# Optimization experiments

Measured on AMD Instinct MI355X. Metric: run time of the kernel, lower is better.

Reference implementation:

```python
"""Interleaved hybrid decoder trunk: DEPTH pre-norm residual layers.
Layer i uses token mixer (i mod 4): A chunked causal gMLP spatial gating, B causal multi-scale pooling,
C Griffin RG-LRU recurrent block, D short gated convolution. Every layer is followed by a causal
conv-gated FFN. A final RMSNorm is applied at the end.
Input x: (BATCH, SEQ, D_MODEL) float32. Output: (BATCH, SEQ, D_MODEL).
"""
import jax, jax.numpy as jnp
from jax import lax

D_MODEL = 1024
BATCH = 8
SEQ = 4096
DEPTH = 4

N_MIXERS = 4
EPS = 1e-6
A_CHUNK = 128
A_WIDTH = 2048
A_GROUPS = 4
B_WIDTH = 1024
B_WINDOWS = (2, 4, 8, 16)
B_GROUPS = 4
C_WIDTH = 1024
C_HEADS = 4
C_CONV = 4
C_GATE_C = 8.0
D_WIDTH = 1024
D_CONV = 3
FFN_WIDTH = 2816
FFN_CONV = 3


def rms_norm(x, g):
    xf = x.astype(jnp.float32)
    y = xf * lax.rsqrt(jnp.mean(xf * xf, axis=-1, keepdims=True) + EPS)
    return (y * g.astype(jnp.float32)).astype(x.dtype)


def causal_dwconv(x, w):
    k_taps = w.shape[0]
    s = x.shape[1]
    xp = jnp.pad(x, ((0, 0), (k_taps - 1, 0), (0, 0)))
    y = xp[:, 0:s] * w[0]
    for k in range(1, k_taps):
        y = y + xp[:, k:k + s] * w[k]
    return y


def mixer_gmlp(h, w_in, b_in, v_norm_g, w_s, b_s, w_out):
    bsz, s, _ = h.shape
    z = jax.nn.gelu(h @ w_in + b_in)
    u, v = jnp.split(z, 2, axis=-1)
    v = rms_norm(v, v_norm_g)
    gw = A_WIDTH // A_GROUPS
    v = v.reshape(bsz, s // A_CHUNK, A_CHUNK, A_GROUPS, gw)
    mask = jnp.tril(jnp.ones((A_CHUNK, A_CHUNK), dtype=bool))
    ws = jnp.where(mask, w_s, jnp.zeros_like(w_s))
    v = jnp.einsum('gts,bcsgd->bctgd', ws, v) + b_s.T[:, :, None]
    v = v.reshape(bsz, s, A_WIDTH)
    return (u * v) @ w_out


def mixer_pool(h, w_in, w_grp, b_grp, scale, w_out):
    bsz, s, _ = h.shape
    z = h @ w_in
    gw = B_WIDTH // B_GROUPS
    zf = z.astype(jnp.float32)
    csum = jnp.pad(jnp.cumsum(zf, axis=1), ((0, 0), (1, 0), (0, 0)))
    pos = jnp.arange(s)
    pooled = []
    for gi, win in enumerate(B_WINDOWS):
        c = csum[..., gi * gw:(gi + 1) * gw]
        upper = c[:, 1:]
        lower = jnp.pad(c[:, :s + 1 - win], ((0, 0), (win - 1, 0), (0, 0)))
        cnt = jnp.minimum(pos + 1, win).astype(jnp.float32)
        pooled.append((upper - lower) / cnt[None, :, None])
    p = (jnp.concatenate(pooled, axis=-1) - zf).astype(z.dtype)
    p = p.reshape(bsz, s, B_GROUPS, gw)
    y = jnp.einsum('bsgd,gde->bsge', p, w_grp) + b_grp
    y = y.reshape(bsz, s, B_WIDTH) * scale
    return y @ w_out


def mixer_rglru(h, w_in, b_in, conv_w, conv_b, w_a, b_a, w_i, b_i, lam, w_out):
    bsz, s, _ = h.shape
    z = h @ w_in + b_in
    gate, xr = jnp.split(z, 2, axis=-1)
    gate = jax.nn.gelu(gate)
    xr = causal_dwconv(xr, conv_w) + conv_b
    hw = C_WIDTH // C_HEADS
    xh = xr.reshape(bsz, s, C_HEADS, hw)
    r = jax.nn.sigmoid(jnp.einsum('bshd,hde->bshe', xh, w_a) + b_a).reshape(bsz, s, C_WIDTH)
    ig = jax.nn.sigmoid(jnp.einsum('bshd,hde->bshe', xh, w_i) + b_i).reshape(bsz, s, C_WIDTH)
    log_a = (-C_GATE_C * r.astype(jnp.float32)) * jax.nn.softplus(-lam.astype(jnp.float32))
    a = jnp.exp(log_a)
    mult = jnp.sqrt(-jnp.expm1(2.0 * log_a))
    bterm = mult * (ig * xr).astype(jnp.float32)

    def combine(left, right):
        a1, b1 = left
        a2, b2 = right
        return a1 * a2, a2 * b1 + b2

    _, hs = lax.associative_scan(combine, (a, bterm), axis=1)
    y = hs.astype(h.dtype) * gate
    return y @ w_out


def mixer_shortconv(h, w_in, conv_w, w_out):
    z = h @ w_in
    b_gate, c_gate, xv = jnp.split(z, 3, axis=-1)
    y = b_gate * causal_dwconv(c_gate * xv, conv_w)
    return y @ w_out


def conv_ffn(h, w_up, conv_w, conv_b, w_down):
    z = causal_dwconv(h @ w_up, conv_w) + conv_b
    g, v = jnp.split(z, 2, axis=-1)
    return (jax.nn.silu(g) * v) @ w_down


def setup_inputs(seed: int = 0) -> dict:
    key = jax.random.key(seed)
    keys = iter(jax.random.split(key, 64))
    n_a, n_b, n_c, n_d = (len(range(m, DEPTH, N_MIXERS)) for m in range(N_MIXERS))
    d = D_MODEL

    def nrm(shape, scale):
        return scale * jax.random.normal(next(keys), shape, jnp.float32)

    def gain(shape):
        return 1.0 + nrm(shape, 0.02)

    inp = {}
    inp["x"] = nrm((BATCH, SEQ, d), 1.0)
    inp["a_norm_g"] = gain((n_a, d))
    inp["a_w_in"] = nrm((n_a, d, 2 * A_WIDTH), d ** -0.5)
    inp["a_b_in"] = nrm((n_a, 2 * A_WIDTH), 0.02)
    inp["a_v_norm_g"] = gain((n_a, A_WIDTH))
    inp["a_w_s"] = nrm((n_a, A_GROUPS, A_CHUNK, A_CHUNK), A_CHUNK ** -0.5)
    inp["a_b_s"] = 1.0 + nrm((n_a, A_GROUPS, A_CHUNK), 0.1)
    inp["a_w_out"] = nrm((n_a, A_WIDTH, d), 0.5 * A_WIDTH ** -0.5)
    gwb = B_WIDTH // B_GROUPS
    inp["b_norm_g"] = gain((n_b, d))
    inp["b_w_in"] = nrm((n_b, d, B_WIDTH), d ** -0.5)
    inp["b_w_grp"] = nrm((n_b, B_GROUPS, gwb, gwb), gwb ** -0.5)
    inp["b_b_grp"] = nrm((n_b, B_GROUPS, gwb), 0.02)
    inp["b_scale"] = 1.0 + nrm((n_b, B_WIDTH), 0.1)
    inp["b_w_out"] = nrm((n_b, B_WIDTH, d), 0.5 * B_WIDTH ** -0.5)
    hwc = C_WIDTH // C_HEADS
    inp["c_norm_g"] = gain((n_c, d))
    inp["c_w_in"] = nrm((n_c, d, 2 * C_WIDTH), d ** -0.5)
    inp["c_b_in"] = nrm((n_c, 2 * C_WIDTH), 0.02)
    inp["c_conv_w"] = nrm((n_c, C_CONV, C_WIDTH), C_CONV ** -0.5)
    inp["c_conv_b"] = nrm((n_c, C_WIDTH), 0.02)
    inp["c_w_a"] = nrm((n_c, C_HEADS, hwc, hwc), hwc ** -0.5)
    inp["c_b_a"] = nrm((n_c, C_HEADS, hwc), 0.02)
    inp["c_w_i"] = nrm((n_c, C_HEADS, hwc, hwc), hwc ** -0.5)
    inp["c_b_i"] = nrm((n_c, C_HEADS, hwc), 0.02)
    u = jax.random.uniform(next(keys), (n_c, C_WIDTH), jnp.float32, minval=0.9, maxval=0.999)
    sgm = u ** (1.0 / C_GATE_C)
    inp["c_lambda"] = jnp.log(sgm) - jnp.log1p(-sgm)
    inp["c_w_out"] = nrm((n_c, C_WIDTH, d), C_WIDTH ** -0.5)
    inp["d_norm_g"] = gain((n_d, d))
    inp["d_w_in"] = nrm((n_d, d, 3 * D_WIDTH), d ** -0.5)
    inp["d_conv_w"] = nrm((n_d, D_CONV, D_WIDTH), D_CONV ** -0.5)
    inp["d_w_out"] = nrm((n_d, D_WIDTH, d), 0.5 * D_WIDTH ** -0.5)
    inp["ffn_norm_g"] = gain((DEPTH, d))
    inp["ffn_w_up"] = nrm((DEPTH, d, 2 * FFN_WIDTH), d ** -0.5)
    inp["ffn_conv_w"] = nrm((DEPTH, FFN_CONV, 2 * FFN_WIDTH), FFN_CONV ** -0.5)
    inp["ffn_conv_b"] = nrm((DEPTH, 2 * FFN_WIDTH), 0.02)
    inp["ffn_w_down"] = nrm((DEPTH, FFN_WIDTH, d), FFN_WIDTH ** -0.5)
    inp["final_norm_g"] = gain((d,))
    return inp


def reference(x,
              a_norm_g, a_w_in, a_b_in, a_v_norm_g, a_w_s, a_b_s, a_w_out,
              b_norm_g, b_w_in, b_w_grp, b_b_grp, b_scale, b_w_out,
              c_norm_g, c_w_in, c_b_in, c_conv_w, c_conv_b, c_w_a, c_b_a, c_w_i, c_b_i, c_lambda, c_w_out,
              d_norm_g, d_w_in, d_conv_w, d_w_out,
              ffn_norm_g, ffn_w_up, ffn_conv_w, ffn_conv_b, ffn_w_down,
              final_norm_g):
    for layer in range(DEPTH):
        m, j = layer % N_MIXERS, layer // N_MIXERS
        if m == 0:
            x = x + mixer_gmlp(rms_norm(x, a_norm_g[j]), a_w_in[j], a_b_in[j], a_v_norm_g[j],
                               a_w_s[j], a_b_s[j], a_w_out[j])
        elif m == 1:
            x = x + mixer_pool(rms_norm(x, b_norm_g[j]), b_w_in[j], b_w_grp[j], b_b_grp[j],
                               b_scale[j], b_w_out[j])
        elif m == 2:
            x = x + mixer_rglru(rms_norm(x, c_norm_g[j]), c_w_in[j], c_b_in[j], c_conv_w[j], c_conv_b[j],
                                c_w_a[j], c_b_a[j], c_w_i[j], c_b_i[j], c_lambda[j], c_w_out[j])
        else:
            x = x + mixer_shortconv(rms_norm(x, d_norm_g[j]), d_w_in[j], d_conv_w[j], d_w_out[j])
        x = x + conv_ffn(rms_norm(x, ffn_norm_g[layer]), ffn_w_up[layer], ffn_conv_w[layer],
                         ffn_conv_b[layer], ffn_w_down[layer])
    return rms_norm(x, final_norm_g)
```

## Files before the change

### kernel.hip

```cpp
#include <hip/hip_runtime.h>
#include <hip/hip_cooperative_groups.h>
#include <cstdio>
#include <cstdint>
namespace cg = cooperative_groups;

#define LAS __attribute__((address_space(3)))
typedef unsigned short bf16_t;
typedef short bf16x8 __attribute__((ext_vector_type(8)));
typedef float f32x4 __attribute__((ext_vector_type(4)));
typedef unsigned u32x4 __attribute__((ext_vector_type(4)));
typedef unsigned u32x2 __attribute__((ext_vector_type(2)));
typedef float f32x2v __attribute__((ext_vector_type(2)));

constexpr int M = 32768, D = 1024, SEQ = 4096;
constexpr int FFW = 2816;
constexpr float EPS = 1e-6f;
constexpr int NTHREADS = 512;
#ifndef FFN_WGM
#define FFN_WGM 4
#endif
constexpr int LDS_BYTES = 147456;
constexpr size_t MiB = 1u << 20;

constexpr size_t WS_SS = 0;
// ... 94 lines not shown
    u32x4 zv[16 + WIN - 1];
    if (rb > 0) {
#pragma unroll
        for (int i = 0; i < WIN - 1; ++i) zv[i] = *(const u32x4*)(zb + (ptrdiff_t)(i - (WIN - 1)) * D); }
#pragma unroll
    for (int i = 0; i < 16; ++i) zv[WIN - 1 + i] = *(const u32x4*)(zb + (size_t)i * D);
    float S[8];
#pragma unroll
    for (int j = 0; j < 8; ++j) S[j] = 0.f;
    if (rb > 0) {
#pragma unroll
        for (int i = 0; i < WIN - 1; ++i) { float z[8]; unpack8(zv[i], z);
#pragma unroll
            for (int j = 0; j < 8; ++j) S[j] += z[j]; } }
#pragma unroll
    for (int r = 0; r < 16; ++r) { float z[8], o[8]; unpack8(zv[WIN - 1 + r], z);
        const float inv = (rb > 0 || r + 1 >= WIN) ? (1.0f / (float)WIN) : (1.0f / (float)(r + 1));
#pragma unroll
        for (int j = 0; j < 8; ++j) { S[j] += z[j]; o[j] = S[j] * inv - z[j]; }
        *(u32x4*)(yb + (size_t)r * D) = pack8(o);
        if (rb > 0 || r + 1 >= WIN) { float zo[8]; unpack8(zv[r], zo);
#pragma unroll
            for (int j = 0; j < 8; ++j) S[j] -= zo[j]; } }
}

namespace pg8 {
constexpr int BM = 256, BK = 64, HALF = 128, HTB = HALF * BK * 2, STAGE_BYTES = 8 * HTB, NXCD = 8, WGM = 8;
__device__ __forceinline__ int lds_byte(int r, int c) { const int st = (r >> 4) * 2 + (c >> 5), rr = r & 15, cc = c & 31, ob = rr * 64 + cc * 2; return st * 1024 + (ob ^ (((ob >> 9) & 1) << 5)); }
__device__ __forceinline__ void stage_rc(int b, int& R, int& C) { const int st = b / 1024, sb = b % 1024, swz = sb ^ (((sb >> 9) & 1) << 5); R = (st >> 1) * 16 + swz / 64; C = (st & 1) * 32 + (swz % 64) / 2; }
__device__ __forceinline__ int perm32(int rho) { const int n = rho >> 4, i = rho & 15; return 8 * (i >> 2) + 4 * n + (i & 3); }

struct Unit { int pm, pn; };
struct Gemm { const bf16_t* A; const bf16_t* Bt; int lda, K, nM, nN, ashift, astep; };

struct StaticOrder {
    int nM, nN, nwg, G, c, wgm;
    __device__ void init(int nM_, int nN_, int G_, int c_, int wgm_ = WGM) { nM = nM_; nN = nN_; nwg = nM * nN; G = G_; c = c_; wgm = wgm_; }
    __device__ bool next(int i, Unit& u) const {
        const long L = (long)i * G + c; if (L >= nwg) return false;
        int wgid = (int)L; { const int q = nwg / NXCD, r = nwg % NXCD, xcd = wgid % NXCD, off = wgid / NXCD; wgid = (xcd < r ? xcd * (q + 1) : r * (q + 1) + (xcd - r) * q) + off; }
        const int nig = wgm * nN, gid = wgid / nig, fm = gid * wgm, gsz = (nM - fm) < wgm ? (nM - fm) : wgm;
        u.pm = fm + ((wgid % nig) % gsz); u.pn = (wgid % nig) / gsz; return true;
    }
};

template <class Epi>
__device__ __forceinline__ void gemm_phase(LAS unsigned char* lds, const Gemm g, const StaticOrder& S, const Epi& E, const int tid) {
    const int wid = __builtin_amdgcn_readfirstlane(tid >> 6), lane = tid & 63, wr = wid >> 2, wc = wid & 3, fr = lane & 15, fq = lane >> 4;
    int K = g.K, lda = g.lda; asm volatile("" : "+s"(K), "+s"(lda));
    const int nt = K / BK;
    unsigned voffA[2], voffB[2];
#pragma unroll
    for (int i = 0; i < 2; ++i) { int R, C; stage_rc(tid * 16 + i * 8192, R, C); const int Rb = Epi::PERM ? ((R & ~31) + perm32(R & 31)) : R;
        voffA[i] = (unsigned)(R * lda + C) * 2u; voffB[i] = (unsigned)(Rb * K + C) * 2u; }
    const size_t kstep = (size_t)(BK * 2);
    const size_t hstepA = (size_t)HALF * lda * 2, hstepB = (size_t)HALF * K * 2;
    const size_t tstepA = 2 * hstepA, tstepB = 2 * hstepB;
    const unsigned ldsw = (unsigned)wid * 1024u;
    const int aoff = lds_byte(wr * 64 + fr, fq * 8), boff = lds_byte(wc * 32 + fr, fq * 8);
#define PG8_SA(b, h) (((b) * 2 + (h)) * HTB)
#define PG8_SB(b, h) ((4 + (b) * 2 + (h)) * HTB)
#define PG8_STAGE(bufoff, gbase, voff) do { _Pragma("unroll") for (int _i = 0; _i < 2; ++_i) \
        __builtin_amdgcn_global_load_lds((const unsigned*)((const char*)(gbase) + (voff)[_i]), (LAS unsigned*)(lds + (bufoff) + ldsw + _i * 8192), 16, 0, 0); } while (0)
#define PG8_LDA(dst, b, h) do { _Pragma("unroll") for (int m = 0; m < 4; ++m) _Pragma("unroll") for (int k = 0; k < 2; ++k) dst[m][k] = *(const LAS bf16x8*)(lds + PG8_SA(b, h) + aoff + m * 2048 + k * 1024); } while (0)
#define PG8_LDB(dst, b, h) do { _Pragma("unroll") for (int n = 0; n < 2; ++n) _Pragma("unroll") for (int k = 0; k < 2; ++k) dst[n][k] = *(const LAS bf16x8*)(lds + PG8_SB(b, h) + boff + n * 2048 + k * 1024); } while (0)
#define PG8_MMA(ai, bj, At, Bt) do { __builtin_amdgcn_s_setprio(1); _Pragma("unroll") for (int m = 0; m < 4; ++m) _Pragma("unroll") for (int n = 0; n < 2; ++n) _Pragma("unroll") for (int k = 0; k < 2; ++k) \
        acc[ai][bj][m][n] = __builtin_amdgcn_mfma_f32_16x16x32_bf16(Bt[n][k], At[m][k], acc[ai][bj][m][n], 0, 0, 0); __builtin_amdgcn_s_setprio(0); } while (0)
#define PG8_WAIT_V(n) asm volatile("s_waitcnt vmcnt(" #n ")" ::: "memory")
#define PG8_WAIT_L(n) asm volatile("s_waitcnt lgkmcnt(" #n ")" ::: "memory")
#define PG8_BAR __builtin_amdgcn_s_barrier()
#define PG8_SCHED __builtin_amdgcn_sched_barrier(0)
    Unit cur, nxt; int ui = 0;
    if (!S.next(0, cur)) return;
    f32x4 acc[2][2][4][2];
#pragma unroll
    for (int a = 0; a < 2; ++a)
#pragma unroll
        for (int b = 0; b < 2; ++b)
#pragma unroll
            for (int m = 0; m < 4; ++m)
#pragma unroll
                for (int n = 0; n < 2; ++n) acc[a][b][m][n] = (f32x4){0.f, 0.f, 0.f, 0.f};
    bf16x8 At[4][2], B0[2][2], B1[2][2];
    const char* cA = (const char*)g.A + (size_t)cur.pm * tstepA + (size_t)((cur.pn >> g.ashift) * g.astep) * 2; const char* cB = (const char*)g.Bt + (size_t)cur.pn * tstepB;
    PG8_STAGE(PG8_SB(0, 0), cB, voffB); PG8_STAGE(PG8_SB(0, 1), cB + hstepB, voffB); PG8_STAGE(PG8_SA(0, 0), cA, voffA); PG8_STAGE(PG8_SA(0, 1), cA + hstepA, voffA);
    if (wr == 1) PG8_BAR;
    PG8_WAIT_V(2); PG8_BAR;
    PG8_STAGE(PG8_SB(1, 0), cB + kstep, voffB); PG8_STAGE(PG8_SA(1, 0), cA + kstep, voffA); PG8_STAGE(PG8_SB(1, 1), cB + hstepB + kstep, voffB);
    PG8_WAIT_V(6); PG8_BAR;
    for (;;) {
        const bool has_next = S.next(ui + 1, nxt);
        const char* nA = has_next ? (const char*)g.A + (size_t)nxt.pm * tstepA + (size_t)((nxt.pn >> g.ashift) * g.astep) * 2 : cA; const char* nB = has_next ? (const char*)g.Bt + (size_t)nxt.pn * tstepB : cB;
        for (int t = 0; t < nt; t += 2) {
            const bool last = (t == nt - 2);
            const char* a1 = cA + (size_t)(t + 1) * kstep;
            const char* a2 = last ? nA : cA + (size_t)(t + 2) * kstep; const char* b2 = last ? nB : cB + (size_t)(t + 2) * kstep;
            const char* a3 = a2 + kstep; const char* b3 = b2 + kstep;
            PG8_LDB(B0, 0, 0); PG8_LDB(B1, 0, 1); PG8_SCHED; PG8_LDA(At, 0, 0); PG8_STAGE(PG8_SA(1, 1), a1 + hstepA, voffA);
            PG8_WAIT_V(8); PG8_WAIT_L(0); PG8_BAR; PG8_MMA(0, 0, At, B0); PG8_MMA(0, 1, At, B1); PG8_BAR; PG8_SCHED;
            PG8_LDA(At, 0, 1); PG8_STAGE(PG8_SB(0, 0), b2, voffB); PG8_STAGE(PG8_SB(0, 1), b2 + hstepB, voffB); PG8_STAGE(PG8_SA(0, 0), a2, voffA);
            PG8_WAIT_V(8); PG8_WAIT_L(0); PG8_BAR; PG8_MMA(1, 0, At, B0); PG8_MMA(1, 1, At, B1); PG8_BAR; PG8_SCHED;
            PG8_LDB(B0, 1, 0); PG8_LDB(B1, 1, 1); PG8_SCHED; PG8_LDA(At, 1, 0); PG8_STAGE(PG8_SA(0, 1), a2 + hstepA, voffA);
            PG8_WAIT_V(8); PG8_WAIT_L(0); PG8_BAR; PG8_MMA(0, 0, At, B0); PG8_MMA(0, 1, At, B1); PG8_BAR; PG8_SCHED;
            PG8_LDA(At, 1, 1); PG8_STAGE(PG8_SB(1, 0), b3, voffB); PG8_STAGE(PG8_SB(1, 1), b3 + hstepB, voffB); PG8_STAGE(PG8_SA(1, 0), a3, voffA);
            PG8_WAIT_V(8); PG8_WAIT_L(0); PG8_BAR; PG8_MMA(1, 0, At, B0); PG8_MMA(1, 1, At, B1); PG8_BAR; PG8_SCHED;
        }
        if (wr == 0) PG8_BAR;
        E(acc, cur, wr, wc, 0, 0);
        if (!has_next) break;
#pragma unroll
        for (int a = 0; a < 2; ++a)
#pragma unroll
            for (int b = 0; b < 2; ++b)
#pragma unroll
                for (int m = 0; m < 4; ++m)
#pragma unroll
                    for (int n = 0; n < 2; ++n) acc[a][b][m][n] = (f32x4){0.f, 0.f, 0.f, 0.f};
        cur = nxt; cA = nA; cB = nB; ++ui;
        if (wr == 1) PG8_BAR;
    }
    PG8_WAIT_V(0);
    PG8_BAR;
#undef PG8_SA
#undef PG8_SB
#undef PG8_STAGE
#undef PG8_LDA
#undef PG8_LDB
#undef PG8_MMA
#undef PG8_WAIT_V
#undef PG8_WAIT_L
#undef PG8_BAR
#undef PG8_SCHED
}


struct EpiZ {
    static constexpr bool PERM = true;
    bf16_t* O; int ldc; const float* bias; int split_cols; size_t split_stride; const float* ss; int act_pn; float* ssv; int ssv_pn0; LAS float* R;
    int post; const bf16_t* pin; bf16_t* pout; const float* pw; const float* pb;
    __device__ __forceinline__ void operator()(const f32x4 (&acc)[2][2][4][2], const Unit& u, int wr, int wc, int fr, int fq) const {
        { const int l_ = lane_id_hw(); fr = l_ & 15; fq = l_ >> 4; }
        if (ss) { if (*(volatile LAS int*)(R + 256) != u.pm) {
            const int wv = 4 * wr + wc; if (wv < 4) { const int r = wv * 64 + fq * 16 + fr; R[r] = rsqrtf(sum16(ss + (size_t)(u.pm * BM + r) * 16) * (1.0f / 1024.0f) + EPS); }
            asm volatile("s_waitcnt lgkmcnt(0)" ::: "memory"); __builtin_amdgcn_s_barrier(); asm volatile("" ::: "memory");
            if (wv == 0 && fq == 0 && fr == 0) *(volatile LAS int*)(R + 256) = u.pm; } }
        const int row0 = u.pm * BM + wr * 64 + fr; int colt = u.pn * BM; bf16_t* base = O;
        if (split_cols) { const int t = colt / split_cols; base += (size_t)t * split_stride; colt -= t * split_cols; }
        const int col0 = colt + wc * 32 + 8 * fq, bcol0 = u.pn * BM + wc * 32 + 8 * fq;
        const bool act = (u.pn < act_pn);
        const bool dss = (ssv != nullptr) && (u.pn >= ssv_pn0);
        f32x4 bv[2][2];
#pragma unroll
        for (int bj = 0; bj < 2; ++bj)
#pragma unroll
            for (int n = 0; n < 2; ++n) bv[bj][n] = bias ? *(const f32x4*)(bias + bcol0 + bj * HALF + 4 * n) : (f32x4){0.f, 0.f, 0.f, 0.f};
#pragma unroll
        for (int ai = 0; ai < 2; ++ai)
#pragma unroll
            for (int m = 0; m < 4; ++m) {
                const int row = row0 + ai * HALF + m * 16;
                float rs = 1.0f; if (ss) rs = R[wr * 64 + fr + ai * HALF + m * 16];
                bf16_t* rowp = base + (size_t)row * ldc + col0; float sq = 0.f;
#pragma unroll
                for (int bj = 0; bj < 2; ++bj) { f32x4 v0 = acc[ai][bj][m][0] * rs + bv[bj][0], v1 = acc[ai][bj][m][1] * rs + bv[bj][1];
                    if (act) { const f32x2v a = gelu_tanh_pk((f32x2v){v0[0], v0[1]}), b = gelu_tanh_pk((f32x2v){v0[2], v0[3]}), c = gelu_tanh_pk((f32x2v){v1[0], v1[1]}), d = gelu_tanh_pk((f32x2v){v1[2], v1[3]});
                        v0 = (f32x4){a.x, a.y, b.x, b.y}; v1 = (f32x4){c.x, c.y, d.x, d.y}; }
                    sq += (v0[0] * v0[0] + v0[1] * v0[1]) + (v0[2] * v0[2] + v0[3] * v0[3]) + (v1[0] * v1[0] + v1[1] * v1[1]) + (v1[2] * v1[2] + v1[3] * v1[3]);
                    u32x4 w; w.x = cvt_pk_bf16(v0[0], v0[1]); w.y = cvt_pk_bf16(v0[2], v0[3]); w.z = cvt_pk_bf16(v1[0], v1[1]); w.w = cvt_pk_bf16(v1[2], v1[3]);
                    *(u32x4*)(rowp + bj * HALF) = w; }
                if (dss) { sq += __shfl_xor(sq, 16); sq += __shfl_xor(sq, 32); if (fq == 0) ssv[(size_t)row * 32 + (u.pn - ssv_pn0) * 4 + wc] = sq; }
                asm volatile("" ::: "memory");
            }
        if (post != 0 && u.pn >= (post == 1 ? 8 : post == 2 ? 4 : 0)) {
            asm volatile("s_waitcnt vmcnt(0)" ::: "memory"); __builtin_amdgcn_s_barrier(); asm volatile("" ::: "memory");
            const int t = (4 * wr + wc) * 64 + fq * 16 + fr, cb0 = (u.pn - (post == 1 ? 8 : post == 2 ? 4 : 0)) * 256;
            const int c = cb0 + (t & 31) * 8, rb = t >> 5, rowb = u.pm * BM + rb * 16;
            if (post == 3) {
                const bf16_t* zb = pin + (size_t)rowb * D + c; bf16_t* yb = pout + (size_t)rowb * D + c;
                if (u.pn == 0) pool_post<2>(zb, yb, rb); else if (u.pn == 1) pool_post<4>(zb, yb, rb); else if (u.pn == 2) pool_post<8>(zb, yb, rb); else pool_post<16>(zb, yb, rb);
            } else if (post == 1) {
                const bf16_t* zb = pin + (size_t)rowb * 3072 + c; bf16_t* yb = pout + (size_t)rowb * D + c;
                f32x4 w[3][2];
#pragma unroll
                for (int k = 0; k < 3; ++k) { w[k][0] = *(const f32x4*)(pw + k * 1024 + c); w[k][1] = *(const f32x4*)(pw + k * 1024 + c + 4); }
                float p2[8], p1[8];
#pragma unroll
                for (int j = 0; j < 8; ++j) { p2[j] = 0.f; p1[j] = 0.f; }
                if (rb > 0) { float a_[8], b_[8]; unpack8(*(const u32x4*)(zb - 2 * 3072 + 1024), a_); unpack8(*(const u32x4*)(zb - 2 * 3072 + 2048), b_);
#pragma unroll
                    for (int j = 0; j < 8; ++j) p2[j] = a_[j] * b_[j];
                    unpack8(*(const u32x4*)(zb - 3072 + 1024), a_); unpack8(*(const u32x4*)(zb - 3072 + 2048), b_);
#pragma unroll
                    for (int j = 0; j < 8; ++j) p1[j] = a_[j] * b_[j]; }
#pragma unroll
                for (int hf = 0; hf < 2; ++hf) {
                    u32x4 cv[8], xv[8], bv[8];
#pragma unroll
                    for (int i = 0; i < 8; ++i) { const bf16_t* zr = zb + (size_t)(hf * 8 + i) * 3072; bv[i] = *(const u32x4*)zr; cv[i] = *(const u32x4*)(zr + 1024); xv[i] = *(const u32x4*)(zr + 2048); }
#pragma unroll
                    for (int i = 0; i < 8; ++i) { float cf[8], xf[8], bf[8], o[8]; unpack8(cv[i], cf); unpack8(xv[i], xf); unpack8(bv[i], bf);
#pragma unroll
                        for (int j = 0; j < 8; ++j) { const float pr = cf[j] * xf[j]; o[j] = bf[j] * (w[0][j >> 2][j & 3] * p2[j] + (w[1][j >> 2][j & 3] * p1[j] + w[2][j >> 2][j & 3] * pr)); p2[j] = p1[j]; p1[j] = pr; }
                        *(u32x4*)(yb + (size_t)(hf * 8 + i) * D) = pack8(o); }
                }
            } else {
                const bf16_t* zb = pin + (size_t)rowb * D + c; bf16_t* yb = pout + (size_t)rowb * D + c;
                f32x4 w[4][2], bb[2];
#pragma unroll
                for (int k = 0; k < 4; ++k) { w[k][0] = *(const f32x4*)(pw + k * 1024 + c); w[k][1] = *(const f32x4*)(pw + k * 1024 + c + 4); }
                bb[0] = *(const f32x4*)(pb + c); bb[1] = *(const f32x4*)(pb + c + 4);
                float q3[8], q2[8], q1[8];
#pragma unroll
                for (int j = 0; j < 8; ++j) { q3[j] = 0.f; q2[j] = 0.f; q1[j] = 0.f; }
                if (rb > 0) { unpack8(*(const u32x4*)(zb - 3 * D), q3); unpack8(*(const u32x4*)(zb - 2 * D), q2); unpack8(*(const u32x4*)(zb - D), q1); }
#pragma unroll
                for (int hf = 0; hf < 2; ++hf) {
                    u32x4 zv[8];
#pragma unroll
                    for (int i = 0; i < 8; ++i) zv[i] = *(const u32x4*)(zb + (size_t)(hf * 8 + i) * D);
#pragma unroll
                    for (int i = 0; i < 8; ++i) { float zf[8], o[8]; unpack8(zv[i], zf);
#pragma unroll
                        for (int j = 0; j < 8; ++j) { o[j] = bb[j >> 2][j & 3] + w[0][j >> 2][j & 3] * q3[j] + (w[1][j >> 2][j & 3] * q2[j] + (w[2][j >> 2][j & 3] * q1[j] + w[3][j >> 2][j & 3] * zf[j])); q3[j] = q2[j]; q2[j] = q1[j]; q1[j] = zf[j]; }
                        *(u32x4*)(yb + (size_t)(hf * 8 + i) * D) = pack8(o); }
                }
            }
        }
    }
};

struct EpiRes {
    static constexpr bool PERM = true;
    bf16_t* xb; float* ssn;
    __device__ __forceinline__ void operator()(const f32x4 (&acc)[2][2][4][2], const Unit& u, int wr, int wc, int fr, int fq) const {
        { const int l_ = lane_id_hw(); fr = l_ & 15; fq = l_ >> 4; }
        const int row0 = u.pm * BM + wr * 64 + fr, col0 = u.pn * BM + wc * 32 + 8 * fq;
        u32x4 xo[2][4][2];
#pragma unroll
        for (int ai = 0; ai < 2; ++ai)
#pragma unroll
            for (int m = 0; m < 4; ++m) { const size_t off = (size_t)(row0 + ai * HALF + m * 16) * D + col0;
#pragma unroll
                for (int bj = 0; bj < 2; ++bj) xo[ai][m][bj] = *(const u32x4*)(xb + off + bj * HALF); }
#pragma unroll
        for (int ai = 0; ai < 2; ++ai) {
#pragma unroll
            for (int m = 0; m < 4; ++m) { const int row = row0 + ai * HALF + m * 16; const size_t off = (size_t)row * D + col0; float sq = 0.f;
#pragma unroll
                for (int bj = 0; bj < 2; ++bj) {
                    float xf[8]; unpack8(xo[ai][m][bj], xf);
                    const f32x4 x0 = (f32x4){xf[0], xf[1], xf[2], xf[3]} + acc[ai][bj][m][0], x1 = (f32x4){xf[4], xf[5], xf[6], xf[7]} + acc[ai][bj][m][1];
                    sq += (x0[0] * x0[0] + x0[1] * x0[1]) + (x0[2] * x0[2] + x0[3] * x0[3]) + (x1[0] * x1[0] + x1[1] * x1[1]) + (x1[2] * x1[2] + x1[3] * x1[3]);
                    u32x4 w; w.x = cvt_pk_bf16(x0[0], x0[1]); w.y = cvt_pk_bf16(x0[2], x0[3]); w.z = cvt_pk_bf16(x1[0], x1[1]); w.w = cvt_pk_bf16(x1[2], x1[3]);
                    *(u32x4*)(xb + off + bj * HALF) = w; }
                sq += __shfl_xor(sq, 16); sq += __shfl_xor(sq, 32); if (fq == 0) ssn[(size_t)row * 16 + u.pn * 4 + wc] = sq; }
            asm volatile("" ::: "memory");
        }
    }
};

struct EpiResFinal {
    static constexpr bool PERM = true;
    const bf16_t* xb; float* ssn; unsigned* cnt; float* out; const float* g; LAS float* R;
    __device__ __forceinline__ void operator()(f32x4 (&acc)[2][2][4][2], const Unit& u, int wr, int wc, int fr, int fq) const {
        { const int l_ = lane_id_hw(); fr = l_ & 15; fq = l_ >> 4; }
        const int row0 = u.pm * BM + wr * 64 + fr, col0 = u.pn * BM + wc * 32 + 8 * fq, wv = 4 * wr + wc;
        u32x4 xo[2][4][2];
#pragma unroll
        for (int ai = 0; ai < 2; ++ai)
#pragma unroll
            for (int m = 0; m < 4; ++m) { const size_t off = (size_t)(row0 + ai * HALF + m * 16) * D + col0;
#pragma unroll
                for (int bj = 0; bj < 2; ++bj) xo[ai][m][bj] = *(const u32x4*)(xb + off + bj * HALF); }
#pragma unroll
        for (int ai = 0; ai < 2; ++ai)
#pragma unroll
            for (int m = 0; m < 4; ++m) { const int row = row0 + ai * HALF + m * 16; float sq = 0.f;
#pragma unroll
                for (int bj = 0; bj < 2; ++bj) {
                    float xf[8]; unpack8(xo[ai][m][bj], xf);
                    const f32x4 x0 = (f32x4){xf[0], xf[1], xf[2], xf[3]} + acc[ai][bj][m][0], x1 = (f32x4){xf[4], xf[5], xf[6], xf[7]} + acc[ai][bj][m][1];
                    sq += (x0[0] * x0[0] + x0[1] * x0[1]) + (x0[2] * x0[2] + x0[3] * x0[3]) + (x1[0] * x1[0] + x1[1] * x1[1]) + (x1[2] * x1[2] + x1[3] * x1[3]);
                    acc[ai][bj][m][0] = x0; acc[ai][bj][m][1] = x1; }
                sq += __shfl_xor(sq, 16); sq += __shfl_xor(sq, 32);
                if (fq == 0) __hip_atomic_store(ssn + (size_t)row * 16 + u.pn * 4 + wc, sq, __ATOMIC_RELAXED, __HIP_MEMORY_SCOPE_AGENT); }
        asm volatile("s_waitcnt vmcnt(0)" ::: "memory"); __builtin_amdgcn_s_barrier(); asm volatile("" ::: "memory");
        if (wv == 0) {
            if (fq == 0 && fr == 0) __hip_atomic_fetch_add(cnt + u.pm, 1u, __ATOMIC_RELAXED, __HIP_MEMORY_SCOPE_AGENT);
            unsigned sp = 0;
            while ((unsigned)__builtin_amdgcn_readfirstlane((int)__hip_atomic_load(cnt + u.pm, __ATOMIC_RELAXED, __HIP_MEMORY_SCOPE_AGENT)) < 4u) { __builtin_amdgcn_s_sleep(1); if (++sp > (1u << 20)) break; }
            __builtin_amdgcn_fence(__ATOMIC_ACQUIRE, "agent");
            asm volatile("s_waitcnt vmcnt(0)" ::: "memory");
        }
        __builtin_amdgcn_s_barrier(); asm volatile("" ::: "memory");
        if (wv < 4) { const int r = wv * 64 + fq * 16 + fr; const float* pp = ssn + (size_t)(u.pm * BM + r) * 16; float q = 0.f;
#pragma unroll
            for (int k = 0; k < 16; ++k) q += __hip_atomic_load(pp + k, __ATOMIC_RELAXED, __HIP_MEMORY_SCOPE_AGENT);
            R[r] = rsqrtf(q * (1.0f / 1024.0f) + EPS); }
        asm volatile("s_waitcnt lgkmcnt(0)" ::: "memory"); __builtin_amdgcn_s_barrier(); asm volatile("" ::: "memory");
        *(volatile LAS int*)(R + 256) = -1;
        f32x4 gv[2][2];
#pragma unroll
        for (int bj = 0; bj < 2; ++bj) { gv[bj][0] = *(const f32x4*)(g + col0 + bj * HALF); gv[bj][1] = *(const f32x4*)(g + col0 + bj * HALF + 4); }
#pragma unroll
        for (int ai = 0; ai < 2; ++ai)
#pragma unroll
            for (int m = 0; m < 4; ++m) { const int rl = wr * 64 + fr + ai * HALF + m * 16; const float rs = R[rl]; float* op = out + (size_t)(u.pm * BM + rl) * D + col0;
#pragma unroll
                for (int bj = 0; bj < 2; ++bj) { *(f32x4*)(op + bj * HALF) = acc[ai][bj][m][0] * rs * gv[bj][0]; *(f32x4*)(op + bj * HALF + 4) = acc[ai][bj][m][1] * rs * gv[bj][1]; } }
    }
};

__device__ __forceinline__ float softplus_neg(float l) { const float e = __expf(-l); return (e < 0.03f) ? e * (1.0f - e * (0.5f - e * (0.33333333f - 0.25f * e))) : __logf(1.0f + e); }
__device__ __forceinline__ float one_minus_exp(float x) { return 1.0f - __expf(x); }
struct EpiGate {
    static constexpr bool PERM = true;
    const bf16_t* xrc; const float* b_a; const float* b_i; const float* lam; unsigned* AB; float* Ls; float* Hs;
    __device__ __forceinline__ void operator()(const f32x4 (&acc)[2][2][4][2], const Unit& u, int wr, int wc, int fr, int fq) const {
        { const int l_ = lane_id_hw(); fr = l_ & 15; fq = l_ >> 4; }
        const int row0 = u.pm * BM + wr * 64 + fr, c0 = (u.pn >> 1) * 256 + (u.pn & 1) * 128 + wc * 32 + 8 * fq;
#pragma unroll
        for (int hf = 0; hf < 2; ++hf) {
            const f32x4 lv = *(const f32x4*)(lam + c0 + 4 * hf), bav = *(const f32x4*)(b_a + c0 + 4 * hf), biv = *(const f32x4*)(b_i + c0 + 4 * hf);
            f32x4 sp;
#pragma unroll
            for (int j = 0; j < 4; ++j) sp[j] = 8.0f * softplus_neg(lv[j]);
#pragma unroll
            for (int ai = 0; ai < 2; ++ai)
#pragma unroll
                for (int m = 0; m < 4; ++m) {
                    const int row = row0 + ai * HALF + m * 16; const size_t off = (size_t)row * D + c0 + 4 * hf;
                    const u32x2 xw = *(const u32x2*)(xrc + off); const float xr[4] = {bf_lo(xw.x), bf_hi(xw.x), bf_lo(xw.y), bf_hi(xw.y)};
                    u32x4 w;
#pragma unroll
                    for (int j2 = 0; j2 < 2; ++j2) { const int j = 2 * j2;
                        const f32x2v rp = (f32x2v){acc[ai][0][m][hf][j], acc[ai][0][m][hf][j + 1]} + (f32x2v){bav[j], bav[j + 1]}, ip = (f32x2v){acc[ai][1][m][hf][j], acc[ai][1][m][hf][j + 1]} + (f32x2v){biv[j], biv[j + 1]};
                        const f32x2v er = rp * (-1.4426950408889634f), ei = ip * (-1.4426950408889634f);
                        f32x2v tr, ti; tr.x = __builtin_amdgcn_exp2f(er.x); tr.y = __builtin_amdgcn_exp2f(er.y); ti.x = __builtin_amdgcn_exp2f(ei.x); ti.y = __builtin_amdgcn_exp2f(ei.y);
                        const f32x2v dr = __builtin_elementwise_min(tr, (f32x2v){1e18f, 1e18f}) + 1.0f, di = __builtin_elementwise_min(ti, (f32x2v){1e18f, 1e18f}) + 1.0f, dd = dr * di;
                        f32x2v t2; t2.x = __builtin_amdgcn_rcpf(dd.x); t2.y = __builtin_amdgcn_rcpf(dd.y);
                        const f32x2v r = t2 * di, ig = t2 * dr;
                        const f32x2v la = r * (f32x2v){-sp[j], -sp[j + 1]}, e2 = la * 2.8853900817779268f;
                        f32x2v a2; a2.x = __builtin_amdgcn_exp2f(e2.x); a2.y = __builtin_amdgcn_exp2f(e2.y);
                        const f32x2v om = __builtin_elementwise_max(1.0f - a2, (f32x2v){0.f, 0.f}); f32x2v mult; mult.x = __builtin_amdgcn_sqrtf(om.x); mult.y = __builtin_amdgcn_sqrtf(om.y);
                        const f32x2v bt = (mult * ig) * (f32x2v){xr[j], xr[j + 1]};
                        w[j] = pack_f16(la.x, bt.x); w[j + 1] = pack_f16(la.y, bt.y); }
                    *(u32x4*)(AB + off) = w;
                    asm volatile("" ::: "memory");
                }
        }
        asm volatile("s_waitcnt vmcnt(0)" ::: "memory"); __builtin_amdgcn_s_barrier(); asm volatile("" ::: "memory");
        { const int t = (4 * wr + wc) * 64 + fq * 16 + fr, chunk = t >> 7, c = (u.pn >> 1) * 256 + (u.pn & 1) * 128 + (t & 127), r0 = u.pm * BM + chunk * 64;
          const unsigned* ab = AB + (size_t)r0 * D + c; float h = 0.f, L = 0.f;
#pragma unroll
          for (int b4 = 0; b4 < 4; ++b4) { unsigned w[16];
#pragma unroll
              for (int i = 0; i < 16; ++i) w[i] = ab[(size_t)(b4 * 16 + i) * D];
#pragma unroll
              for (int i = 0; i < 16; ++i) { const float la = f16_lo(w[i]); h = __expf(la) * h + f16_hi(w[i]); L += la; } }
          const size_t o = (size_t)(r0 >> 6) * 1024 + c; Ls[o] = L; Hs[o] = h; }
    }
};

__device__ __forceinline__ float dpp_ror1(float v) { return __builtin_bit_cast(float, __builtin_amdgcn_mov_dpp(__builtin_bit_cast(int, v), 0x121, 0xf, 0xf, false)); }
__device__ __forceinline__ float dpp_ror2(float v) { return __builtin_bit_cast(float, __builtin_amdgcn_mov_dpp(__builtin_bit_cast(int, v), 0x122, 0xf, 0xf, false)); }
__device__ __forceinline__ float dpp_shr1(float old, float v) { return __builtin_bit_cast(float, __builtin_amdgcn_update_dpp(__builtin_bit_cast(int, old), __builtin_bit_cast(int, v), 0x111, 0xf, 0xf, false)); }
__device__ __forceinline__ float dpp_shr2(float old, float v) { return __builtin_bit_cast(float, __builtin_amdgcn_update_dpp(__builtin_bit_cast(int, old), __builtin_bit_cast(int, v), 0x112, 0xf, 0xf, false)); }
struct EpiFfn {
    static constexpr bool PERM = true;
    bf16_t* A2; const float* ss; const float* cw; const float* cb; float* ZS; LAS float* H;
    __device__ __forceinline__ void operator()(f32x4 (&acc)[2][2][4][2], const Unit& u, int wr, int wc, int fr, int fq) const {
        { const int l_ = lane_id_hw(); fr = l_ & 15; fq = l_ >> 4; }
        const int row0 = u.pm * BM + wr * 64 + fr, tcol = wc * 32 + 8 * fq, c0 = u.pn * 128 + tcol;
        LAS float* R = H + 3 * 2 * 256; LAS float* WL = R + 256 + 64;
        f32x2v wl2; int wl_idx;
        { const int t2 = ((4 * wr + wc) * 64 + fq * 16 + fr) * 2, k = t2 >> 8, tc = t2 & 255; wl_idx = t2;
          const float* src = (k < 3 ? cw + k * 5632 : cb) + (tc >> 7) * FFW + u.pn * 128 + (tc & 127); wl2 = *(const f32x2v*)src; }
        if (*(volatile LAS int*)(R + 256) != u.pm) {
            const int wv = 4 * wr + wc, l_ = lane_id_hw(); if (wv < 4) { const int r = wv * 64 + l_; R[r] = rsqrtf(sum16(ss + (size_t)(u.pm * BM + r) * 16) * (1.0f / 1024.0f) + EPS); }
            asm volatile("s_waitcnt lgkmcnt(0)" ::: "memory"); __builtin_amdgcn_s_barrier(); asm volatile("" ::: "memory");
            if (wv == 0 && l_ == 0) *(volatile LAS int*)(R + 256) = u.pm; }
#pragma unroll
        for (int ai = 0; ai < 2; ++ai)
#pragma unroll
            for (int m = 0; m < 4; ++m) { const float rs = R[wr * 64 + fr + ai * HALF + m * 16];
#pragma unroll
                for (int bj = 0; bj < 2; ++bj) { acc[ai][bj][m][0] *= rs; acc[ai][bj][m][1] *= rs; } }
#pragma unroll
        for (int ai = 0; ai < 2; ++ai) { const int sl = 2 * ai + wr;
            if (fr >= 14) {
#pragma unroll
                for (int bj = 0; bj < 2; ++bj)
#pragma unroll
                    for (int n = 0; n < 2; ++n) {
                        if (sl < 3) *(LAS f32x4*)(H + (sl * 2 + (fr - 14)) * 256 + bj * 128 + tcol + 4 * n) = acc[ai][bj][3][n];
                        else *(f32x4*)(ZS + ((size_t)u.pm * 4 + 2 + (fr - 14)) * 5632 + bj * FFW + c0 + 4 * n) = acc[ai][bj][3][n]; } }
            if (sl == 0 && fr < 2) {
#pragma unroll
                for (int bj = 0; bj < 2; ++bj)
#pragma unroll
                    for (int n = 0; n < 2; ++n) *(f32x4*)(ZS + ((size_t)u.pm * 4 + fr) * 5632 + bj * FFW + c0 + 4 * n) = acc[ai][bj][0][n]; } }
        *(LAS f32x2v*)(WL + wl_idx) = wl2;
        asm volatile("s_waitcnt lgkmcnt(0)" ::: "memory"); __builtin_amdgcn_s_barrier(); asm volatile("" ::: "memory"); __builtin_amdgcn_sched_barrier(0);
        int row0b = row0; asm volatile("" : "+v"(row0b));
#pragma unroll
        for (int hf = 0; hf < 2; ++hf) {
            __builtin_amdgcn_sched_barrier(0);
            const int c = c0 + 4 * hf;
            const LAS float* wl = WL + tcol + 4 * hf;
            const f32x4 wg0 = *(const LAS f32x4*)(wl), wg1 = *(const LAS f32x4*)(wl + 256), wg2 = *(const LAS f32x4*)(wl + 512), bg = *(const LAS f32x4*)(wl + 768);
            const f32x4 wv0 = *(const LAS f32x4*)(wl + 128), wv1 = *(const LAS f32x4*)(wl + 384), wv2 = *(const LAS f32x4*)(wl + 640), bvv = *(const LAS f32x4*)(wl + 896);
#pragma unroll
            for (int ai = 0; ai < 2; ++ai) { const int sl = 2 * ai + wr;
                f32x4 qg = (f32x4){0.f, 0.f, 0.f, 0.f}, qv = (f32x4){0.f, 0.f, 0.f, 0.f};
                if (sl > 0) { const LAS float* hp = H + ((sl - 1) * 2 + (fr & 1)) * 256 + tcol + 4 * hf; qg = *(const LAS f32x4*)hp; qv = *(const LAS f32x4*)(hp + 128); }
#pragma unroll
                for (int m = 0; m < 4; ++m) {
                    const f32x4 cg = acc[ai][0][m][hf], cv = acc[ai][1][m][hf]; float o[4];
#pragma unroll
                    for (int j2 = 0; j2 < 2; ++j2) {
                        const int j = 2 * j2;
                        const f32x2v g1 = {dpp_shr1(dpp_ror1(qg[j]), cg[j]), dpp_shr1(dpp_ror1(qg[j + 1]), cg[j + 1])}, g2 = {dpp_shr2(dpp_ror2(qg[j]), cg[j]), dpp_shr2(dpp_ror2(qg[j + 1]), cg[j + 1])};
                        const f32x2v v1 = {dpp_shr1(dpp_ror1(qv[j]), cv[j]), dpp_shr1(dpp_ror1(qv[j + 1]), cv[j + 1])}, v2 = {dpp_shr2(dpp_ror2(qv[j]), cv[j]), dpp_shr2(dpp_ror2(qv[j + 1]), cv[j + 1])};
                        const f32x2v c_g = {cg[j], cg[j + 1]}, c_v = {cv[j], cv[j + 1]};
                        const f32x2v gc = (f32x2v){wg0[j], wg0[j + 1]} * g2 + ((f32x2v){wg1[j], wg1[j + 1]} * g1 + ((f32x2v){wg2[j], wg2[j + 1]} * c_g + (f32x2v){bg[j], bg[j + 1]}));
                        const f32x2v vc = (f32x2v){wv0[j], wv0[j + 1]} * v2 + ((f32x2v){wv1[j], wv1[j + 1]} * v1 + ((f32x2v){wv2[j], wv2[j + 1]} * c_v + (f32x2v){bvv[j], bvv[j + 1]}));
                        const f32x2v e = gc * (-1.4426950408889634f); f32x2v t; t.x = __builtin_amdgcn_exp2f(e.x); t.y = __builtin_amdgcn_exp2f(e.y);
                        const f32x2v d = t + 1.0f; f32x2v r; r.x = __builtin_amdgcn_rcpf(d.x); r.y = __builtin_amdgcn_rcpf(d.y);
                        const f32x2v oo = (gc * r) * vc; o[j] = oo.x; o[j + 1] = oo.y; }
                    u32x2 w; w.x = cvt_pk_bf16(o[0], o[1]); w.y = cvt_pk_bf16(o[2], o[3]);
                    *(u32x2*)(A2 + (size_t)(row0b + ai * HALF + m * 16) * FFW + c) = w;
                    qg = cg; qv = cv; }
                __builtin_amdgcn_sched_barrier(0); }
        }
    }
};
}

struct TrJob { const float* W; const float* gain; bf16_t* dst; int ldw, sc0, nblk, K, drb, inter, r; bool found; };
__device__ __forceinline__ TrJob tr_select(const Params& p, bf16_t* WB, int it) {
    int r = it; bool found = false;
    int wi = 0, ldw = 0, sc0 = 0, nblk = 1, K = 64, drb = 0, inter = 0, gi = -1, goff = 0; size_t woff = 0, doff = 0;
#define JOB(wi_, woff_, ldw_, sc0_, ncols_, K_, doff_, drb_, inter_, gi_, goff_) if (!found) { const int ni = ((K_) / 64) * ((ncols_) / 32); if (r < ni) { wi = (wi_); woff = (size_t)(woff_); ldw = (ldw_); sc0 = (sc0_); nblk = (ncols_) / 32; K = (K_); doff = (size_t)(doff_); drb = (drb_); inter = (inter_); gi = (gi_); goff = (goff_); found = true; } else r -= ni; }
    JOB(2, 0, 4096, 0, 4096, 1024, O_A_IN, 0, 0, 1, 0)
    JOB(7, 0, 1024, 0, 1024, 2048, O_A_OUT, 0, 0, -1, 0)
    JOB(9, 0, 1024, 0, 1024, 1024, O_B_IN, 0, 0, 8, 0)
    for (int g = 0; g < 4; ++g) JOB(10, g * 65536, 256, 0, 256, 256, O_B_GRP + g * 65536, 0, 0, -1, 0)
    JOB(13, 0, 1024, 0, 1024, 1024, O_B_OUT, 0, 0, 12, 0)
    JOB(15, 0, 2048, 0, 2048, 1024, O_C_IN, 0, 0, 14, 0)
    for (int h = 0; h < 4; ++h) { JOB(19, h * 65536, 256, 0, 256, 256, O_C_GATE, h * 512, 1, -1, 0) JOB(21, h * 65536, 256, 0, 256, 256, O_C_GATE, h * 512 + 128, 1, -1, 0) }
    JOB(24, 0, 1024, 0, 1024, 1024, O_C_OUT, 0, 0, -1, 0)
    JOB(26, 0, 3072, 0, 3072, 1024, O_D_IN, 0, 0, 25, 0)
    JOB(28, 0, 1024, 0, 1024, 1024, O_D_OUT, 0, 0, -1, 0)
    for (int l = 0; l < 4; ++l) {
        JOB(30, (size_t)l * 1024 * 5632, 5632, 0, 2816, 1024, O_F + l * (F_UP_SZ + F_DN_SZ), 0, 1, 29, l * 1024)
        JOB(30, (size_t)l * 1024 * 5632, 5632, 2816, 2816, 1024, O_F + l * (F_UP_SZ + F_DN_SZ), 128, 1, 29, l * 1024)
        JOB(33, (size_t)l * 2816 * 1024, 1024, 0, 1024, 2816, O_F + l * (F_UP_SZ + F_DN_SZ) + F_UP_SZ, 0, 0, -1, 0)
    }
#undef JOB
    TrJob j; j.W = p.in[wi] + woff; j.gain = (gi >= 0) ? p.in[gi] + goff : nullptr; j.dst = WB + doff; j.ldw = ldw; j.sc0 = sc0; j.nblk = nblk; j.K = K; j.drb = drb; j.inter = inter; j.r = r; j.found = found;
    return j;
}
__device__ __forceinline__ void tr_load(const TrJob& j, float (&wv)[32], int lane) {
    const int kb = j.r / j.nblk, nb = j.r % j.nblk, k0 = 64 * kb, c0 = 32 * nb;
    const float* src = j.W + (size_t)(k0 + (lane >> 5)) * j.ldw + j.sc0 + c0 + (lane & 31);
#pragma unroll
    for (int i = 0; i < 32; ++i) wv[i] = src[(size_t)(2 * i) * j.ldw];
}
__device__ __forceinline__ void tr_store(const TrJob& j, const float (&wv)[32], LAS float* scr, int lane) {
    const int kb = j.r / j.nblk, nb = j.r % j.nblk, k0 = 64 * kb, c0 = 32 * nb;
#pragma unroll
    for (int i = 0; i < 32; ++i) { const int kk = 2 * i + (lane >> 5); scr[kk * 33 + (lane & 31)] = wv[i]; }
    asm volatile("s_waitcnt lgkmcnt(0)" ::: "memory");
    const int c = lane & 7;
    f32x4 g0 = (f32x4){1.f, 1.f, 1.f, 1.f}, g1 = g0;
    if (j.gain) { g0 = *(const f32x4*)(j.gain + k0 + 8 * c); g1 = *(const f32x4*)(j.gain + k0 + 8 * c + 4); }
#pragma unroll
    for (int q = 0; q < 4; ++q) { const int n = (lane >> 3) + 8 * q; const LAS float* s = scr + (8 * c) * 33 + n;
        const int crel = c0 + n; const int drow = j.drb + (j.inter ? ((crel >> 7) * 256 + (crel & 127)) : crel);
        u32x4 o; o.x = cvt_pk_bf16(s[0 * 33] * g0[0], s[1 * 33] * g0[1]); o.y = cvt_pk_bf16(s[2 * 33] * g0[2], s[3 * 33] * g0[3]); o.z = cvt_pk_bf16(s[4 * 33] * g1[0], s[5 * 33] * g1[1]); o.w = cvt_pk_bf16(s[6 * 33] * g1[2], s[7 * 33] * g1[3]);
        *(u32x4*)(j.dst + (size_t)drow * j.K + k0 + 8 * c) = o; }
    asm volatile("s_waitcnt lgkmcnt(0)" ::: "memory");
}

__device__ __forceinline__ void prologue_phase(const Params& p, LAS unsigned char* lds, const int tid, const int bx) {
// ... 383 lines not shown
```

Before: 3.938 ms.

## Permute FFN GEMM A-rows so causal conv neighbours stay in-lane, drop DPP shifts

Adds a row permutation to the A-operand staging of the FFN up-projection GEMM, so each lane's four m-fragments hold consecutive sequence rows. The fused causal depthwise conv epilogue can then take its previous-row taps straight from neighbouring accumulator registers, needing only one DPP shift per fragment group instead of two DPP ror/shr pairs per element. Halo rows saved to LDS and the global spill buffer are adjusted to match, and the row-scale load becomes one vector LDS read. Separately, the gate epilogue swaps its shared-reciprocal-with-clamp trick for two independent reciprocals, which costs an extra rcp but removes the clamp and multiplies.

New measurement: 3.920 ms, median of 3. About the same (-0.5%).

```diff
diff --git a/kernel.hip b/kernel.hip
--- a/kernel.hip
+++ b/kernel.hip
@@ -170,7 +170,8 @@
     unsigned voffA[2], voffB[2];
 #pragma unroll
     for (int i = 0; i < 2; ++i) { int R, C; stage_rc(tid * 16 + i * 8192, R, C); const int Rb = Epi::PERM ? ((R & ~31) + perm32(R & 31)) : R;
-        voffA[i] = (unsigned)(R * lda + C) * 2u; voffB[i] = (unsigned)(Rb * K + C) * 2u; }
+        const int Ra = Epi::ROWPERM ? ((R & ~63) | ((R & 15) << 2) | ((R >> 4) & 3)) : R;
+        voffA[i] = (unsigned)(Ra * lda + C) * 2u; voffB[i] = (unsigned)(Rb * K + C) * 2u; }
     const size_t kstep = (size_t)(BK * 2);
     const size_t hstepA = (size_t)HALF * lda * 2, hstepB = (size_t)HALF * K * 2;
     const size_t tstepA = 2 * hstepA, tstepB = 2 * hstepB;
@@ -253,7 +254,7 @@
 
 
 struct EpiZ {
-    static constexpr bool PERM = true;
+    static constexpr bool PERM = true, ROWPERM = false;
     bf16_t* O; int ldc; const float* bias; int split_cols; size_t split_stride; const float* ss; int act_pn; float* ssv; int ssv_pn0; LAS float* R;
     int post; const bf16_t* pin; bf16_t* pout; const float* pw; const float* pb;
     __device__ __forceinline__ void operator()(const f32x4 (&acc)[2][2][4][2], const Unit& u, int wr, int wc, int fr, int fq) const {
@@ -348,7 +349,7 @@
 };
 
 struct EpiRes {
-    static constexpr bool PERM = true;
+    static constexpr bool PERM = true, ROWPERM = false;
     bf16_t* xb; float* ssn;
     __device__ __forceinline__ void operator()(const f32x4 (&acc)[2][2][4][2], const Unit& u, int wr, int wc, int fr, int fq) const {
         { const int l_ = lane_id_hw(); fr = l_ & 15; fq = l_ >> 4; }
@@ -378,7 +379,7 @@
 };
 
 struct EpiResFinal {
-    static constexpr bool PERM = true;
+    static constexpr bool PERM = true, ROWPERM = false;
     const bf16_t* xb; float* ssn; unsigned* cnt; float* out; const float* g; LAS float* R;
     __device__ __forceinline__ void operator()(f32x4 (&acc)[2][2][4][2], const Unit& u, int wr, int wc, int fr, int fq) const {
         { const int l_ = lane_id_hw(); fr = l_ & 15; fq = l_ >> 4; }
@@ -432,7 +433,7 @@
 __device__ __forceinline__ float softplus_neg(float l) { const float e = __expf(-l); return (e < 0.03f) ? e * (1.0f - e * (0.5f - e * (0.33333333f - 0.25f * e))) : __logf(1.0f + e); }
 __device__ __forceinline__ float one_minus_exp(float x) { return 1.0f - __expf(x); }
 struct EpiGate {
-    static constexpr bool PERM = true;
+    static constexpr bool PERM = true, ROWPERM = false;
     const bf16_t* xrc; const float* b_a; const float* b_i; const float* lam; unsigned* AB; float* Ls; float* Hs;
     __device__ __forceinline__ void operator()(const f32x4 (&acc)[2][2][4][2], const Unit& u, int wr, int wc, int fr, int fq) const {
         { const int l_ = lane_id_hw(); fr = l_ & 15; fq = l_ >> 4; }
@@ -455,9 +456,7 @@
                         const f32x2v rp = (f32x2v){acc[ai][0][m][hf][j], acc[ai][0][m][hf][j + 1]} + (f32x2v){bav[j], bav[j + 1]}, ip = (f32x2v){acc[ai][1][m][hf][j], acc[ai][1][m][hf][j + 1]} + (f32x2v){biv[j], biv[j + 1]};
                         const f32x2v er = rp * (-1.4426950408889634f), ei = ip * (-1.4426950408889634f);
                         f32x2v tr, ti; tr.x = __builtin_amdgcn_exp2f(er.x); tr.y = __builtin_amdgcn_exp2f(er.y); ti.x = __builtin_amdgcn_exp2f(ei.x); ti.y = __builtin_amdgcn_exp2f(ei.y);
-                        const f32x2v dr = __builtin_elementwise_min(tr, (f32x2v){1e18f, 1e18f}) + 1.0f, di = __builtin_elementwise_min(ti, (f32x2v){1e18f, 1e18f}) + 1.0f, dd = dr * di;
-                        f32x2v t2; t2.x = __builtin_amdgcn_rcpf(dd.x); t2.y = __builtin_amdgcn_rcpf(dd.y);
-                        const f32x2v r = t2 * di, ig = t2 * dr;
+                        const f32x2v dr = tr + 1.0f, di = ti + 1.0f; f32x2v r, ig; r.x = __builtin_amdgcn_rcpf(dr.x); r.y = __builtin_amdgcn_rcpf(dr.y); ig.x = __builtin_amdgcn_rcpf(di.x); ig.y = __builtin_amdgcn_rcpf(di.y);
                         const f32x2v la = r * (f32x2v){-sp[j], -sp[j + 1]}, e2 = la * 2.8853900817779268f;
                         f32x2v a2; a2.x = __builtin_amdgcn_exp2f(e2.x); a2.y = __builtin_amdgcn_exp2f(e2.y);
                         const f32x2v om = __builtin_elementwise_max(1.0f - a2, (f32x2v){0.f, 0.f}); f32x2v mult; mult.x = __builtin_amdgcn_sqrtf(om.x); mult.y = __builtin_amdgcn_sqrtf(om.y);
@@ -485,11 +484,11 @@
 __device__ __forceinline__ float dpp_shr1(float old, float v) { return __builtin_bit_cast(float, __builtin_amdgcn_update_dpp(__builtin_bit_cast(int, old), __builtin_bit_cast(int, v), 0x111, 0xf, 0xf, false)); }
 __device__ __forceinline__ float dpp_shr2(float old, float v) { return __builtin_bit_cast(float, __builtin_amdgcn_update_dpp(__builtin_bit_cast(int, old), __builtin_bit_cast(int, v), 0x112, 0xf, 0xf, false)); }
 struct EpiFfn {
-    static constexpr bool PERM = true;
+    static constexpr bool PERM = true, ROWPERM = true;
     bf16_t* A2; const float* ss; const float* cw; const float* cb; float* ZS; LAS float* H;
     __device__ __forceinline__ void operator()(f32x4 (&acc)[2][2][4][2], const Unit& u, int wr, int wc, int fr, int fq) const {
         { const int l_ = lane_id_hw(); fr = l_ & 15; fq = l_ >> 4; }
-        const int row0 = u.pm * BM + wr * 64 + fr, tcol = wc * 32 + 8 * fq, c0 = u.pn * 128 + tcol;
+        const int rl0 = wr * 64 + 4 * fr, tcol = wc * 32 + 8 * fq, c0 = u.pn * 128 + tcol;
         LAS float* R = H + 3 * 2 * 256; LAS float* WL = R + 256 + 64;
         f32x2v wl2; int wl_idx;
         { const int t2 = ((4 * wr + wc) * 64 + fq * 16 + fr) * 2, k = t2 >> 8, tc = t2 & 255; wl_idx = t2;
@@ -499,28 +498,32 @@
             asm volatile("s_waitcnt lgkmcnt(0)" ::: "memory"); __builtin_amdgcn_s_barrier(); asm volatile("" ::: "memory");
             if (wv == 0 && l_ == 0) *(volatile LAS int*)(R + 256) = u.pm; }
 #pragma unroll
-        for (int ai = 0; ai < 2; ++ai)
-#pragma unroll
-            for (int m = 0; m < 4; ++m) { const float rs = R[wr * 64 + fr + ai * HALF + m * 16];
-#pragma unroll
-                for (int bj = 0; bj < 2; ++bj) { acc[ai][bj][m][0] *= rs; acc[ai][bj][m][1] *= rs; } }
+        for (int ai = 0; ai < 2; ++ai) { const f32x4 rs4 = *(const LAS f32x4*)(R + rl0 + ai * HALF);
+#pragma unroll
+            for (int m = 0; m < 4; ++m)
+#pragma unroll
+                for (int bj = 0; bj < 2; ++bj) { acc[ai][bj][m][0] *= rs4[m]; acc[ai][bj][m][1] *= rs4[m]; } }
 #pragma unroll
         for (int ai = 0; ai < 2; ++ai) { const int sl = 2 * ai + wr;
-            if (fr >= 14) {
-#pragma unroll
-                for (int bj = 0; bj < 2; ++bj)
-#pragma unroll
-                    for (int n = 0; n < 2; ++n) {
-                        if (sl < 3) *(LAS f32x4*)(H + (sl * 2 + (fr - 14)) * 256 + bj * 128 + tcol + 4 * n) = acc[ai][bj][3][n];
-                        else *(f32x4*)(ZS + ((size_t)u.pm * 4 + 2 + (fr - 14)) * 5632 + bj * FFW + c0 + 4 * n) = acc[ai][bj][3][n]; } }
-            if (sl == 0 && fr < 2) {
-#pragma unroll
-                for (int bj = 0; bj < 2; ++bj)
-#pragma unroll
-                    for (int n = 0; n < 2; ++n) *(f32x4*)(ZS + ((size_t)u.pm * 4 + fr) * 5632 + bj * FFW + c0 + 4 * n) = acc[ai][bj][0][n]; } }
+            if (fr == 15) {
+#pragma unroll
+                for (int k = 0; k < 2; ++k)
+#pragma unroll
+                    for (int bj = 0; bj < 2; ++bj)
+#pragma unroll
+                        for (int n = 0; n < 2; ++n) {
+                            if (sl < 3) *(LAS f32x4*)(H + (sl * 2 + k) * 256 + bj * 128 + tcol + 4 * n) = acc[ai][bj][2 + k][n];
+                            else *(f32x4*)(ZS + ((size_t)u.pm * 4 + 2 + k) * 5632 + bj * FFW + c0 + 4 * n) = acc[ai][bj][2 + k][n]; } }
+            if (sl == 0 && fr == 0) {
+#pragma unroll
+                for (int k = 0; k < 2; ++k)
+#pragma unroll
+                    for (int bj = 0; bj < 2; ++bj)
+#pragma unroll
+                        for (int n = 0; n < 2; ++n) *(f32x4*)(ZS + ((size_t)u.pm * 4 + k) * 5632 + bj * FFW + c0 + 4 * n) = acc[ai][bj][k][n]; } }
         *(LAS f32x2v*)(WL + wl_idx) = wl2;
         asm volatile("s_waitcnt lgkmcnt(0)" ::: "memory"); __builtin_amdgcn_s_barrier(); asm volatile("" ::: "memory"); __builtin_amdgcn_sched_barrier(0);
-        int row0b = row0; asm volatile("" : "+v"(row0b));
+        int rowb = u.pm * BM + rl0; asm volatile("" : "+v"(rowb));
 #pragma unroll
         for (int hf = 0; hf < 2; ++hf) {
             __builtin_amdgcn_sched_barrier(0);
@@ -530,16 +533,21 @@
             const f32x4 wv0 = *(const LAS f32x4*)(wl + 128), wv1 = *(const LAS f32x4*)(wl + 384), wv2 = *(const LAS f32x4*)(wl + 640), bvv = *(const LAS f32x4*)(wl + 896);
 #pragma unroll
             for (int ai = 0; ai < 2; ++ai) { const int sl = 2 * ai + wr;
-                f32x4 qg = (f32x4){0.f, 0.f, 0.f, 0.f}, qv = (f32x4){0.f, 0.f, 0.f, 0.f};
-                if (sl > 0) { const LAS float* hp = H + ((sl - 1) * 2 + (fr & 1)) * 256 + tcol + 4 * hf; qg = *(const LAS f32x4*)hp; qv = *(const LAS f32x4*)(hp + 128); }
+                f32x4 hg62 = (f32x4){0.f, 0.f, 0.f, 0.f}, hg63 = hg62, hv62 = hg62, hv63 = hg62;
+                if (sl > 0) { const LAS float* hp = H + ((sl - 1) * 2) * 256 + tcol + 4 * hf; hg62 = *(const LAS f32x4*)hp; hv62 = *(const LAS f32x4*)(hp + 128); hg63 = *(const LAS f32x4*)(hp + 256); hv63 = *(const LAS f32x4*)(hp + 384); }
+                f32x4 sg3, sg2, sv3, sv2;
+#pragma unroll
+                for (int j = 0; j < 4; ++j) { sg3[j] = dpp_shr1(hg63[j], acc[ai][0][3][hf][j]); sg2[j] = dpp_shr1(hg62[j], acc[ai][0][2][hf][j]); sv3[j] = dpp_shr1(hv63[j], acc[ai][1][3][hf][j]); sv2[j] = dpp_shr1(hv62[j], acc[ai][1][2][hf][j]); }
 #pragma unroll
                 for (int m = 0; m < 4; ++m) {
-                    const f32x4 cg = acc[ai][0][m][hf], cv = acc[ai][1][m][hf]; float o[4];
+                    const f32x4 cg = acc[ai][0][m][hf], cv = acc[ai][1][m][hf];
+                    const f32x4 g1v = (m == 0) ? sg3 : acc[ai][0][m == 0 ? 0 : m - 1][hf], g2v = (m == 0) ? sg2 : (m == 1) ? sg3 : acc[ai][0][m < 2 ? 0 : m - 2][hf];
+                    const f32x4 v1v = (m == 0) ? sv3 : acc[ai][1][m == 0 ? 0 : m - 1][hf], v2v = (m == 0) ? sv2 : (m == 1) ? sv3 : acc[ai][1][m < 2 ? 0 : m - 2][hf];
+                    float o[4];
 #pragma unroll
                     for (int j2 = 0; j2 < 2; ++j2) {
                         const int j = 2 * j2;
-                        const f32x2v g1 = {dpp_shr1(dpp_ror1(qg[j]), cg[j]), dpp_shr1(dpp_ror1(qg[j + 1]), cg[j + 1])}, g2 = {dpp_shr2(dpp_ror2(qg[j]), cg[j]), dpp_shr2(dpp_ror2(qg[j + 1]), cg[j + 1])};
-                        const f32x2v v1 = {dpp_shr1(dpp_ror1(qv[j]), cv[j]), dpp_shr1(dpp_ror1(qv[j + 1]), cv[j + 1])}, v2 = {dpp_shr2(dpp_ror2(qv[j]), cv[j]), dpp_shr2(dpp_ror2(qv[j + 1]), cv[j + 1])};
+                        const f32x2v g1 = {g1v[j], g1v[j + 1]}, g2 = {g2v[j], g2v[j + 1]}, v1 = {v1v[j], v1v[j + 1]}, v2 = {v2v[j], v2v[j + 1]};
                         const f32x2v c_g = {cg[j], cg[j + 1]}, c_v = {cv[j], cv[j + 1]};
                         const f32x2v gc = (f32x2v){wg0[j], wg0[j + 1]} * g2 + ((f32x2v){wg1[j], wg1[j + 1]} * g1 + ((f32x2v){wg2[j], wg2[j + 1]} * c_g + (f32x2v){bg[j], bg[j + 1]}));
                         const f32x2v vc = (f32x2v){wv0[j], wv0[j + 1]} * v2 + ((f32x2v){wv1[j], wv1[j + 1]} * v1 + ((f32x2v){wv2[j], wv2[j + 1]} * c_v + (f32x2v){bvv[j], bvv[j + 1]}));
@@ -547,8 +555,7 @@
                         const f32x2v d = t + 1.0f; f32x2v r; r.x = __builtin_amdgcn_rcpf(d.x); r.y = __builtin_amdgcn_rcpf(d.y);
                         const f32x2v oo = (gc * r) * vc; o[j] = oo.x; o[j + 1] = oo.y; }
                     u32x2 w; w.x = cvt_pk_bf16(o[0], o[1]); w.y = cvt_pk_bf16(o[2], o[3]);
-                    *(u32x2*)(A2 + (size_t)(row0b + ai * HALF + m * 16) * FFW + c) = w;
-                    qg = cg; qv = cv; }
+                    *(u32x2*)(A2 + (size_t)(rowb + ai * HALF + m) * FFW + c) = w; }
                 __builtin_amdgcn_sched_barrier(0); }
         }
     }
```
